# Kernel tuning notes

Measured on AMD Instinct MI355X. Metric: run time of the kernel, lower is better.

The kernel has to match this reference:

```python
import math
import jax
import jax.numpy as jnp
from jax import lax

D_MODEL = 1024
BATCH = 16
SEQ = 256
DEPTH = 2
DEC_BATCH = 2
DEC_SEQ = 1024
PAST_LEN = 256

GRID_W = 64
N_EVEN = (DEPTH + 1) // 2
N_ODD = DEPTH // 2

ATTN_HEADS = 8
ATTN_KV_HEADS = 2
HEAD_DIM = 64
ROPE_THETA = 10000.0
Q_BLOCK = 128
ATTN_Q_DIM = ATTN_HEADS * HEAD_DIM
ATTN_KV_DIM = ATTN_KV_HEADS * HEAD_DIM

SSD_HEADS = 8
SSD_HEAD_DIM = 64
SSD_D_INNER = SSD_HEADS * SSD_HEAD_DIM
SSD_GROUPS = 2
SSD_STATE = 64
SSD_CONV_K = 5
SSD_CHUNK = 128
SSD_CONV_DIM = SSD_D_INNER + 2 * SSD_GROUPS * SSD_STATE

AB_IN_DIM = ATTN_Q_DIM + 2 * ATTN_KV_DIM + SSD_D_INNER + SSD_CONV_DIM + 2 * SSD_HEADS
AB_SPLITS = (ATTN_Q_DIM, ATTN_Q_DIM + ATTN_KV_DIM, ATTN_Q_DIM + 2 * ATTN_KV_DIM,
             ATTN_Q_DIM + 2 * ATTN_KV_DIM + SSD_D_INNER,
             ATTN_Q_DIM + 2 * ATTN_KV_DIM + SSD_D_INNER + SSD_CONV_DIM)
AB_MIX_DIM = ATTN_Q_DIM + SSD_D_INNER

RWKV_HEAD_DIM = 64
RWKV_HEADS = D_MODEL // RWKV_HEAD_DIM
R_DECAY = 64
R_AAA = 64
R_GATE = 128

FFN_DIM = (((8 * D_MODEL + 2) // 3 + 255) // 256) * 256

RMS_EPS = 1e-6
GN_EPS = 64e-5
L2_EPS = 1e-12
F32 = jnp.float32


def rmsnorm(x, g, eps=RMS_EPS):
    xf = x.astype(F32)
    y = xf * lax.rsqrt(jnp.mean(xf * xf, axis=-1, keepdims=True) + eps)
    return (y * g.astype(F32)).astype(x.dtype)


def ada_params(cvec, w, b):
    m = jnp.einsum('...d,de->...e', jax.nn.silu(cvec), w) + b
    return jnp.split(m[..., None, :], 6, axis=-1)


def modulate(h, shift, scale):
    return h * (1 + scale) + shift


def swiglu(h, w_gate, w_up, w_down):
    hid = jax.nn.silu(jnp.einsum('btd,df->btf', h, w_gate)) * jnp.einsum('btd,df->btf', h, w_up)
    return jnp.einsum('btf,fd->btd', hid, w_down)


def grid_rope(n_tokens):
    rows = n_tokens // GRID_W
    row = jnp.repeat(jnp.arange(rows, dtype=F32), GRID_W)
    col = jnp.tile(jnp.arange(GRID_W, dtype=F32), rows)
    n_freq = HEAD_DIM // 4
    inv_freq = ROPE_THETA ** (-jnp.arange(n_freq, dtype=F32) / n_freq)
    ang = jnp.concatenate([row[:, None] * inv_freq, col[:, None] * inv_freq], axis=-1)
    return jnp.cos(ang), jnp.sin(ang)


def apply_rope(x, cos, sin):
    xf = x.astype(F32)
    x1, x2 = jnp.split(xf, 2, axis=-1)
    c = cos[None, :, None, :]
    s = sin[None, :, None, :]
    return jnp.concatenate([x1 * c - x2 * s, x1 * s + x2 * c], axis=-1).astype(x.dtype)


def block_attention(q, k, v):
    b, n, nh, d = q.shape
    kvh = k.shape[2]
    grp = nh // kvh
    nb = n // Q_BLOCK
    qb = jnp.moveaxis(q.reshape(b, nb, Q_BLOCK, kvh, grp, d), 1, 0)
    scale = d ** -0.5

    def one_block(qblk):
        s = jnp.einsum('bqkgd,bskd->bkgqs', qblk, k).astype(F32) * scale
        p = jax.nn.softmax(s, axis=-1).astype(v.dtype)
        return jnp.einsum('bkgqs,bskd->bqkgd', p, v)

    o = lax.map(one_block, qb)
    return jnp.moveaxis(o, 0, 1).reshape(b, n, nh * d)


def centred_dwconv(x, w, b):
    pad = SSD_CONV_K // 2
    n = x.shape[1]
    xp = jnp.pad(x, ((0, 0), (pad, pad), (0, 0)))
    y = b
    for i in range(SSD_CONV_K):
        y = y + xp[:, i:i + n] * w[i]
    return y


def ssd_chunked(x, dt, A, bm, cm, h0):
    b, n, nh, hp = x.shape
    ng, ns = bm.shape[2], bm.shape[3]
    L = SSD_CHUNK
    nc = n // L
    bh = jnp.repeat(bm.astype(F32), nh // ng, axis=2).reshape(b, nc, L, nh, ns)
    ch = jnp.repeat(cm.astype(F32), nh // ng, axis=2).reshape(b, nc, L, nh, ns)
    xdt = (x.astype(F32) * dt[..., None]).reshape(b, nc, L, nh, hp)
    a_cs = jnp.cumsum((dt * A).reshape(b, nc, L, nh), axis=2)
    lower = jnp.tril(jnp.ones((L, L), dtype=bool))[None, None, :, :, None]
    seg = jnp.exp(jnp.where(lower, a_cs[:, :, :, None, :] - a_cs[:, :, None, :, :], -jnp.inf))
    scores = jnp.einsum('bclhn,bcshn->bclsh', ch, bh) * seg
    y_diag = jnp.einsum('bclsh,bcshp->bclhp', scores, xdt)
    decay_end = jnp.exp(a_cs[:, :, -1:, :] - a_cs)
    chunk_states = jnp.einsum('bclhn,bclhp->bchpn', bh * decay_end[..., None], xdt)
    chunk_decay = jnp.exp(a_cs[:, :, -1, :])

    def carry_step(h, inp):
        st, dec = inp
        return h * dec[:, :, None, None] + st, h

    h_final, h_in = lax.scan(carry_step, h0.astype(F32),
                             (jnp.moveaxis(chunk_states, 1, 0), jnp.moveaxis(chunk_decay, 1, 0)))
    h_in = jnp.moveaxis(h_in, 0, 1)
    y_off = jnp.einsum('bclhn,bchpn->bclhp', ch * jnp.exp(a_cs)[..., None], h_in)
    return (y_diag + y_off).reshape(b, n, nh, hp), h_final


def mixer_ab(h, w_in, w_out, q_g, k_g, conv_w, conv_b, dt_bias, a_log, d_skip, ssd_g,
             rope, ctx_k, ctx_v, h0_f, h0_b):
    b, n, _ = h.shape
    proj = jnp.einsum('btd,de->bte', h, w_in)
    q, k, v, z, xbc, dt = jnp.split(proj, AB_SPLITS, axis=-1)
    q = rmsnorm(q.reshape(b, n, ATTN_HEADS, HEAD_DIM), q_g)
    k = rmsnorm(k.reshape(b, n, ATTN_KV_HEADS, HEAD_DIM), k_g)
    v = v.reshape(b, n, ATTN_KV_HEADS, HEAD_DIM)
    if rope is not None:
        q = apply_rope(q, rope[0], rope[1])
        k = apply_rope(k, rope[0], rope[1])
    if ctx_k is None:
        keys, vals = k, v
    else:
        keys = jnp.concatenate([ctx_k.astype(k.dtype), k], axis=1)
        vals = jnp.concatenate([ctx_v.astype(v.dtype), v], axis=1)
    attn = block_attention(q, keys, vals)
    xbc = jax.nn.silu(centred_dwconv(xbc, conv_w, conv_b))
    xs, bm, cm = jnp.split(xbc, [SSD_D_INNER, SSD_D_INNER + SSD_GROUPS * SSD_STATE], axis=-1)
    xs = xs.reshape(b, n, SSD_HEADS, SSD_HEAD_DIM)
    bm = bm.reshape(b, n, SSD_GROUPS, SSD_STATE)
    cm = cm.reshape(b, n, SSD_GROUPS, SSD_STATE)
    dt = jax.nn.softplus(dt.astype(F32).reshape(b, n, 2, SSD_HEADS) + dt_bias.astype(F32))
    A = -jnp.exp(a_log.astype(F32))
    y_f, hf = ssd_chunked(xs, dt[:, :, 0], A[0], bm, cm, h0_f)
    y_b, hb = ssd_chunked(xs[:, ::-1], dt[:, ::-1, 1], A[1], bm[:, ::-1], cm[:, ::-1], h0_b)
    y = y_f + y_b[:, ::-1] + d_skip.astype(F32)[:, None] * xs.astype(F32)
    y = rmsnorm(y.reshape(b, n, SSD_D_INNER) * jax.nn.silu(z.astype(F32)), ssd_g).astype(h.dtype)
    out = jnp.einsum('bte,ed->btd', jnp.concatenate([attn.astype(h.dtype), y], axis=-1), w_out)
    return out, k, v, hf, hb


def centred_shift(x):
    prev = jnp.pad(x, ((0, 0), (1, 0), (0, 0)))[:, :-1]
    nxt = jnp.pad(x, ((0, 0), (0, 1), (0, 0)))[:, 1:]
    return prev - x, nxt - x


def split_heads(t):
    return t.reshape(t.shape[:-1] + (RWKV_HEADS, RWKV_HEAD_DIM))


def rwkv7_scan(r, w, k, v, kk, a, s0):
    def step(S, inp):
        r_t, w_t, k_t, v_t, kk_t, a_t = inp
        sa = jnp.einsum('bhvk,bhk->bhv', S, kk_t)
        S = (S * w_t[:, :, None, :] - sa[..., None] * (kk_t * a_t)[:, :, None, :]
             + v_t[..., None] * k_t[:, :, None, :])
        return S, jnp.einsum('bhvk,bhk->bhv', S, r_t)

    xs = tuple(jnp.moveaxis(t, 1, 0) for t in (r, w, k, v, kk, a))
    s_final, y = lax.scan(step, s0.astype(F32), xs)
    return jnp.moveaxis(y, 0, 1), s_final


def mixer_rwkv(h, mu, w_r, w_k, w_v, w0, w1, w2, a0, a1, a2, g1, g2, k_k, k_a, r_k, ln_g, ln_b, w_o,
               s0_f, s0_b):
    b, n, _ = h.shape
    dp, dn = centred_shift(h)
    xmix = h[:, :, None, :] + dp[:, :, None, :] * mu[0] + dn[:, :, None, :] * mu[1]
    xr, xw, xk, xv, xa, xg = (xmix[:, :, i] for i in range(6))
    r = jnp.einsum('btd,de->bte', xr, w_r).astype(F32)
    k = jnp.einsum('btd,de->bte', xk, w_k).astype(F32)
    v = jnp.einsum('btd,de->bte', xv, w_v).astype(F32)
    wl = w0[:, None, None, :] + jnp.einsum('jbtr,jrd->jbtd', jnp.tanh(jnp.einsum('btd,jdr->jbtr', xw, w1)), w2)
    decay = jnp.exp(-jnp.exp(-jax.nn.softplus(-wl.astype(F32)) - 0.5))
    a = jax.nn.sigmoid((a0[:, None, None, :]
                        + jnp.einsum('jbtr,jrd->jbtd', jnp.einsum('btd,jdr->jbtr', xa, a1), a2)).astype(F32))
    g = jnp.einsum('btr,rd->btd', jax.nn.sigmoid(jnp.einsum('btd,dr->btr', xg, g1)), g2).astype(F32)
    kk = split_heads(k * k_k.astype(F32))
    kk = kk * lax.rsqrt(jnp.sum(kk * kk, axis=-1, keepdims=True) + L2_EPS)
    k_dir = split_heads(k[None] * (1 + (a - 1) * k_a.astype(F32)))
    rh, vh, a_h, w_h = split_heads(r), split_heads(v), split_heads(a), split_heads(decay)
    y_f, s_f = rwkv7_scan(rh, w_h[0], k_dir[0], vh, kk, a_h[0], s0_f)
    y_b, s_b = rwkv7_scan(rh[:, ::-1], w_h[1][:, ::-1], k_dir[1][:, ::-1], vh[:, ::-1], kk[:, ::-1],
                          a_h[1][:, ::-1], s0_b)
    y = y_f + y_b[:, ::-1]
    mean = jnp.mean(y, axis=-1, keepdims=True)
    var = jnp.mean(jnp.square(y - mean), axis=-1, keepdims=True)
# ... rest of the reference not shown
```

## Files before the change

### kernel.hip

```cpp
#include <hip/hip_runtime.h>
#include <cstdio>
#include <cstdint>

#ifndef MK_N_LAUNCHES
#define MK_N_LAUNCHES 1
#endif

#define LAS __attribute__((address_space(3)))
#define GAS __attribute__((address_space(1)))
typedef _Float16 h16;
typedef _Float16 h16x2 __attribute__((ext_vector_type(2)));
typedef _Float16 h16x4 __attribute__((ext_vector_type(4)));
typedef _Float16 h16x8 __attribute__((ext_vector_type(8)));
typedef float f32x4 __attribute__((ext_vector_type(4)));
typedef float f32x2 __attribute__((ext_vector_type(2)));
typedef unsigned u32x4 __attribute__((ext_vector_type(4)));

constexpr int D = 1024, NTOK = 6144, NCTX = 4096, FF = 2816;
constexpr int PROJ_LD = 2176;
constexpr int NPH = 21;
constexpr int NWAVES = 8, NTHREADS = 512;

constexpr size_t MiB = 1u << 20;
constexpr size_t WS_CTL = 0, CTL_ZERO_BYTES = 32768;
// ... 492 lines not shown
        *(h16x8*)(cat + (size_t)row * D + 512 + c0) = o;
    }
}

__device__ __forceinline__ void phase_rwkvmix(const Params& p, const Ctx& c) {
    const int gw = c.bid * NWAVES + c.wave, NGW = c.G * NWAVES, lane = c.lane;
    const float* X = (const float*)(p.ws + WS_X);
    const float* ada = (const float*)(p.ws + WS_ADA);
    const float* g = p.in[I_NMG] + 1024;
    h16* xm = (h16*)(p.ws + WS_XMIX);
    for (int row = gw; row < NTOK; row += NGW) {
        const bool lat = row >= NCTX;
        const int r2 = lat ? row - NCTX : row;
        const int t = lat ? (r2 & 1023) : (r2 & 255), T = lat ? 1024 : 256;
        const float* a = ada + (size_t)(3 + stream_of(row)) * 6144;
        f32x4 h0[4], hp[4], hn[4];
        load_row(X + (size_t)row * D, lane, h0);
        const float r0 = row_rstd(h0);
        const bool hasp = t > 0, hasn = t < T - 1;
        float rp = 0.f, rn = 0.f;
        if (hasp) { load_row(X + (size_t)(row - 1) * D, lane, hp); rp = row_rstd(hp); }
        if (hasn) { load_row(X + (size_t)(row + 1) * D, lane, hn); rn = row_rstd(hn); }
#pragma unroll
        for (int j = 0; j < 4; ++j) {
            const int col = 256 * j + 4 * lane;
            const f32x4 gg = *(const f32x4*)(g + col), sh = *(const f32x4*)(a + col), sc = *(const f32x4*)(a + 1024 + col);
            const f32x4 m = gg * (sc + 1.f);
            const f32x4 hh = h0[j] * r0 * m + sh;
            f32x4 dp = -hh, dn = -hh;
            if (hasp) dp = (hp[j] * rp * m + sh) - hh;
            if (hasn) dn = (hn[j] * rn * m + sh) - hh;
#pragma unroll
            for (int i = 0; i < 6; ++i) {
                const f32x4 m0 = *(const f32x4*)(p.in[I_MU] + i * 1024 + col), m1 = *(const f32x4*)(p.in[I_MU] + (6 + i) * 1024 + col);
                *(h16x4*)(xm + ((size_t)i * NTOK + row) * D + col) = cvt4(hh + dp * m0 + dn * m1);
            }
        }
    }
}

template <int N> __device__ __forceinline__ float dpp_row_shr1(float x) {
    return __builtin_bit_cast(float, __builtin_amdgcn_update_dpp(0x3f800000, __builtin_bit_cast(int, x), 0x110 + N, 0xf, 0xf, false));
}
__device__ __forceinline__ float dpp_bcast15(float x) {
    return __builtin_bit_cast(float, __builtin_amdgcn_update_dpp(0, __builtin_bit_cast(int, x), 0x150 + 15, 0xf, 0xf, false));
}
template <int J> struct TriSolve {
    static __device__ __forceinline__ void run(float (&Tm)[4], const float (&nL)[16]) {
#pragma unroll
        for (int cc = 0; cc < 4; ++cc) { float src_ = Tm[cc]; fmac_bc_safe<J>(Tm[cc], src_, nL[J]); }
        if constexpr (J < 14) TriSolve<J + 1>::run(Tm, nL);
    }
};
__device__ __forceinline__ void phase_rwkvprep(const Params& p, const Ctx& c) {
    const int gw = c.bid * NWAVES + c.wave, NGW = c.G * NWAVES, lane = c.lane;
    const int i = lane & 15, g = lane >> 4;
    LAS unsigned char* scr = c.lds + c.wave * 8192;
    const h16* r16 = (const h16*)(p.ws + WS_R16); const h16* k16 = (const h16*)(p.ws + WS_K16);
    float* bonus = (float*)(p.ws + WS_BONUS);
    for (int item = gw; item < 2 * 384 * 16; item += NGW) {
        const int h = item & 15, rbg = (item >> 4) % 384, dir = item / (16 * 384);
        const int row0 = rbg * 16, row = row0 + (dir ? 15 - i : i);
        h16* dec = (h16*)(p.ws + WS_DEC16) + (size_t)dir * NTOK * D; h16* a16 = (h16*)(p.ws + WS_A16) + (size_t)dir * NTOK * D;
        float kv[16], rv[16], wv[16], av[16];
#pragma unroll
        for (int q = 0; q < 4; ++q) {
            const size_t o = (size_t)row * D + h * 64 + 16 * q + 4 * g;
            const h16x4 k4 = *(const h16x4*)(k16 + o), r4 = *(const h16x4*)(r16 + o), d4 = *(const h16x4*)(dec + o), a4 = *(const h16x4*)(a16 + o);
#pragma unroll
            for (int jj = 0; jj < 4; ++jj) { kv[4 * q + jj] = (float)k4[jj]; rv[4 * q + jj] = (float)r4[jj]; wv[4 * q + jj] = 1.f - (float)d4[jj]; av[4 * q + jj] = (float)a4[jj]; }
        }
        float kap[16], ss = 0.f;
#pragma unroll
        for (int q = 0; q < 4; ++q) {
            const f32x4 kkw = *(const f32x4*)(p.in[I_KKW] + h * 64 + 16 * q + 4 * g);
#pragma unroll
            for (int jj = 0; jj < 4; ++jj) { kap[4 * q + jj] = kv[4 * q + jj] * kkw[jj]; ss += kap[4 * q + jj] * kap[4 * q + jj]; }
        }
        ss = rowsum4(ss);
        const float rn = rsqrtf(ss + 1e-12f);
        float bon = 0.f;
        float beta[16], kt[16];
#pragma unroll
        for (int q = 0; q < 4; ++q) {
            const f32x4 ka4 = *(const f32x4*)(p.in[I_KA] + h * 64 + 16 * q + 4 * g), rk4 = *(const f32x4*)(p.in[I_RK] + h * 64 + 16 * q + 4 * g);
#pragma unroll
            for (int jj = 0; jj < 4; ++jj) {
                const int m = 4 * q + jj;
                kap[m] *= rn; beta[m] = kap[m] * av[m]; kt[m] = kv[m] * (1.f + (av[m] - 1.f) * ka4[jj]);
                bon += rv[m] * kt[m] * rk4[jj];
            }
        }
        bon = rowsum4(bon);
        if (g == 0) bonus[((size_t)dir * NTOK + row) * 16 + h] = bon;
        f32x4 A1 = {0.f, 0.f, 0.f, 0.f}, Lm = A1, N1 = A1, N2 = A1;
        h16 kapo[16], rho[16], kbo[16], bbo[16], kho[16], bho[16];
        float gcv[16];
#pragma unroll
        for (int m = 0; m < 16; ++m) {
            float G = wv[m];
            G *= dpp_row_shr1<1>(G); G *= dpp_row_shr1<2>(G); G *= dpp_row_shr1<4>(G); G *= dpp_row_shr1<8>(G);
            const float Gex = dpp_row_shr1<1>(G), GC = dpp_bcast15(G), rG = __builtin_amdgcn_rcpf(G);
            const float kh = kap[m] * Gex, rh = rv[m] * G, k_h = kt[m] * rG, b_h = beta[m] * rG;
            kapo[m] = (h16)kh; rho[m] = (h16)rh; kbo[m] = (h16)(k_h * GC); bbo[m] = (h16)(b_h * GC); gcv[m] = GC;
            kho[m] = (h16)fminf(fmaxf(k_h, -60000.f), 60000.f); bho[m] = (h16)fminf(fmaxf(b_h, -60000.f), 60000.f);
        }
#pragma unroll
        for (int s = 0; s < 2; ++s) {
            h16x8 ka8, rh8, kh8, bh8;
#pragma unroll
            for (int e = 0; e < 8; ++e) { ka8[e] = kapo[8 * s + e]; rh8[e] = rho[8 * s + e]; kh8[e] = kho[8 * s + e]; bh8[e] = bho[8 * s + e]; }
            A1 = __builtin_amdgcn_mfma_f32_16x16x32_f16(kh8, ka8, A1, 0, 0, 0);
            Lm = __builtin_amdgcn_mfma_f32_16x16x32_f16(bh8, ka8, Lm, 0, 0, 0);
            N1 = __builtin_amdgcn_mfma_f32_16x16x32_f16(kh8, rh8, N1, 0, 0, 0);
            N2 = __builtin_amdgcn_mfma_f32_16x16x32_f16(bh8, rh8, N2, 0, 0, 0);
        }
#pragma unroll
        for (int r = 0; r < 4; ++r) { const int j = 4 * g + r; if (!(j < i)) { A1[r] = 0.f; Lm[r] = 0.f; } if (!(j <= i)) { N1[r] = 0.f; N2[r] = 0.f; } }
        LAS float* Lb = (LAS float*)(scr + 4096);
        *(LAS f32x4*)(Lb + i * 16 + 4 * g) = Lm;
        LAS h16* kbT = (LAS h16*)scr;
#pragma unroll
        for (int m = 0; m < 16; ++m) {
            const int f = m >> 2, kc = 4 * g + (m & 3);
            const int u = ((f * 16 + kc) * 4 + (i >> 2)) * 8 + (i & 3);
            kbT[u] = kbo[m]; kbT[u + 4] = bbo[m];
        }
        asm volatile("s_waitcnt lgkmcnt(0)" ::: "memory");
        float nL[16];
#pragma unroll
        for (int q = 0; q < 4; ++q) { const f32x4 v = *(const LAS f32x4*)(Lb + i * 16 + 4 * q); nL[4 * q] = -v[0]; nL[4 * q + 1] = -v[1]; nL[4 * q + 2] = -v[2]; nL[4 * q + 3] = -v[3]; }
        float Tm[4];
#pragma unroll
        for (int cc = 0; cc < 4; ++cc) Tm[cc] = (i == 4 * g + cc) ? 1.f : 0.f;
        asm volatile("s_nop 1" : "+v"(Tm[0]), "+v"(Tm[1]), "+v"(Tm[2]), "+v"(Tm[3]));
        TriSolve<0>::run(Tm, nL);
        unsigned char* item_o = p.ws + WS_OPS2 + (size_t)item * OPS2_ITEM;
        {
            h16x8 o;
#pragma unroll
            for (int s = 0; s < 2; ++s) {
#pragma unroll
                for (int e = 0; e < 8; ++e) o[e] = kapo[8 * s + e];
                *(h16x8*)(dec + (size_t)(row0 + i) * D + h * 64 + (g * 2 + s) * 8) = o;
#pragma unroll
                for (int e = 0; e < 8; ++e) o[e] = rho[8 * s + e];
                *(h16x8*)(a16 + (size_t)(row0 + i) * D + h * 64 + (g * 2 + s) * 8) = o;
            }
        }
#pragma unroll
        for (int q = 0; q < 4; ++q) *(u32x4*)(item_o + (q * 64 + lane) * 16) = *(const LAS u32x4*)(scr + (q * 64 + lane) * 16);
        *(h16x4*)(item_o + 4096 + (i * 4 + g) * 8) = cvt4(A1);
        { f32x4 t4 = {Tm[0], Tm[1], Tm[2], Tm[3]}; *(h16x4*)(item_o + 4608 + (i * 4 + g) * 8) = cvt4(t4); }
        { h16x8 o; for (int r = 0; r < 4; ++r) { o[r] = (h16)N1[r]; o[4 + r] = (h16)N2[r]; } *(h16x8*)(item_o + 5120 + (i * 4 + g) * 16) = o; }
        if (i == 0) {
#pragma unroll
            for (int q = 0; q < 4; ++q) *(f32x4*)(item_o + 6144 + (16 * q + 4 * g) * 4) = (f32x4){gcv[4 * q], gcv[4 * q + 1], gcv[4 * q + 2], gcv[4 * q + 3]};
        }
        asm volatile("s_waitcnt lgkmcnt(0)" ::: "memory");
    }
}

__device__ __forceinline__ void phase_rwkvpost(const Params& p, const Ctx& c) {
    const int gw = c.bid * NWAVES + c.wave, NGW = c.G * NWAVES, lane = c.lane;
    const h16* y16 = (const h16*)(p.ws + WS_Y16); const h16* v16 = (const h16*)(p.ws + WS_V16); const h16* g16 = (const h16*)(p.ws + WS_G16);
    const float* bonus = (const float*)(p.ws + WS_BONUS);
    h16* hA = (h16*)(p.ws + WS_HA);
    for (int row = gw; row < NTOK; row += NGW) {
        const int c0 = lane * 16;
        float y[16]; float s = 0.f;
#pragma unroll
        for (int e = 0; e < 2; ++e) {
            const h16x8 a = *(const h16x8*)(y16 + (size_t)row * D + c0 + 8 * e), b = *(const h16x8*)(y16 + ((size_t)NTOK + row) * D + c0 + 8 * e);
#pragma unroll
            for (int q = 0; q < 8; ++q) { y[8 * e + q] = (float)a[q] + (float)b[q]; s += y[8 * e + q]; }
        }
        s += __shfl_xor(s, 1); s += __shfl_xor(s, 2);
        const float mean = s * (1.f / 64.f);
        float vs = 0.f;
#pragma unroll
        for (int e = 0; e < 16; ++e) { y[e] -= mean; vs += y[e] * y[e]; }
        vs += __shfl_xor(vs, 1); vs += __shfl_xor(vs, 2);
        const float rstd = rsqrtf(vs * (1.f / 64.f) + 64e-5f);
        const float bon = bonus[row * 16 + (lane >> 2)] + bonus[((size_t)NTOK + row) * 16 + (lane >> 2)];
#pragma unroll
        for (int e = 0; e < 2; ++e) {
            const h16x8 vv = *(const h16x8*)(v16 + (size_t)row * D + c0 + 8 * e), gv = *(const h16x8*)(g16 + (size_t)row * D + c0 + 8 * e);
            h16x8 o;
#pragma unroll
            for (int q = 0; q < 8; ++q) {
                const int cc = c0 + 8 * e + q;
                const float yn = y[8 * e + q] * rstd * p.in[I_LNG][cc] + p.in[I_LNB][cc];
                o[q] = (h16)((yn + bon * (float)vv[q]) * (float)gv[q]);
            }
            *(h16x8*)(hA + (size_t)row * D + c0 + 8 * e) = o;
        }
    }
}

__device__ __forceinline__ void phase_final(const Params& p, const Ctx& c) {
    const int gw = c.bid * NWAVES + c.wave, NGW = c.G * NWAVES;
    const float* X = (const float*)(p.ws + WS_X);
    for (int row = gw; row < NTOK; row += NGW) {
        f32x4 v[4]; load_row(X + (size_t)row * D, c.lane, v);
        const float rstd = row_rstd(v);
#pragma unroll
        for (int j = 0; j < 4; ++j) {
            const int col = 256 * j + 4 * c.lane;
            *(f32x4*)(p.out + O_Y + (size_t)row * D + col) = v[j] * rstd * *(const f32x4*)(p.in[I_FNG] + col);
        }
// ... 215 lines not shown
            for (int fd = 0; fd < 4; ++fd) *(f32x4*)(yo + 16 * fd) = accy[fd];
        }
        {
            const float cd = __expf(acs[127]);
            const int nn = 16 * fn + fr;
#pragma unroll
            for (int e = 0; e < 2; ++e) {
                const int pp = 16 * (fp0 + e) + fr;
                f32x4 st = {0.f, 0.f, 0.f, 0.f};
#pragma unroll
                for (int ks = 0; ks < 4; ++ks) {
                    const h16x8 bf = *(const LAS h16x8*)(BdT + nn * 256 + (((4 * ks + fq) ^ (nn & 15)) << 4));
                    const h16x8 xf = *(const LAS h16x8*)(xdtT + pp * 256 + (((4 * ks + fq) ^ (pp & 15)) << 4));
                    st = __builtin_amdgcn_mfma_f32_16x16x32_f16(bf, xf, st, 0, 0, 0);
                }
                hst[e] = hst[e] * cd + st;
            }
        }
        __syncthreads();
#pragma unroll
        for (int e = 0; e < 2; ++e) {
            const int pp = 16 * (fp0 + e) + fr;
            *(LAS h16x4*)(himg + pp * 128 + (((2 * fn + (fq >> 1)) ^ (pp & 7)) << 4) + (fq & 1) * 8) = cvt4(hst[e]);
        }
    }
#undef SSD_PREFETCH
    if (!lat) {
#pragma unroll
        for (int e = 0; e < 2; ++e) {
            const int pp = 16 * (fp0 + e) + fr, n0 = 16 * fn + 4 * fq;
            *(f32x4*)(p.out + (dir ? O_SSDB : O_SSDF) + sbase + pp * 64 + n0) = hst[e];
        }
    }
    __syncthreads();
}
__device__ __forceinline__ int next_unit(const Params& p, const Ctx& c, int q) {
    volatile LAS int* slot = (volatile LAS int*)(c.lds + LDS_MISC + 64);
    __syncthreads();
    if (c.tid == 0) *slot = (int)atomicAdd((unsigned*)(p.ws + WS_CTL) + 4096 + 64 * q, 1u);
    __syncthreads();
    return *slot;
}
__device__ __forceinline__ void phase_mix0(const Params& p, const Ctx& c, int q) {
    for (int u = next_unit(p, c, q); u < 672 + N_CONV_UNITS; u = next_unit(p, c, q)) {
        if (u >= 672) { if (q == 0) conv_unit(p, c, u - 672); continue; }
        if (u < 32) ssd_unit(p, c, true, u >> 4, (u >> 1) & 7, u & 1);
        else if (u < 160) { const int v = u - 32; attn_unit(p, c, true, v >> 6, (v >> 5) & 1, v & 31); }
        else if (u < 416) { const int v = u - 160; ssd_unit(p, c, false, v >> 4, (v >> 1) & 7, v & 1); }
        else { const int v = u - 416; attn_unit(p, c, false, v >> 4, (v >> 3) & 1, v & 7); }
    }
}

constexpr int RW_SLOT = 12544, RW_NS = 5, RW_PF = 4;
__device__ __forceinline__ void rwkv_unit(const Params& p, const Ctx& c, bool lat, int b, int h) {
    const int lane = c.lane, wave = c.wave;
    const int dir = wave >> 2, q = wave & 3, fr = lane & 15, g = lane >> 4;
    const int T = lat ? 1024 : 256, rowbase = lat ? NCTX + b * 1024 : b * 256, nchunk = T / 16;
    const unsigned char* kapg = p.ws + WS_DEC16 + (size_t)dir * NTOK * D * 2; const unsigned char* rhg = p.ws + WS_A16 + (size_t)dir * NTOK * D * 2;
    const unsigned char* vg = p.ws + WS_V16;
    h16* y16 = (h16*)(p.ws + WS_Y16) + (size_t)dir * NTOK * D;
    LAS unsigned char* ring = c.lds + dir * (RW_NS * RW_SLOT);
    f32x4 St[4];
    const size_t soff = ((size_t)(b * 16 + h) * 64 + 16 * q + fr) * 64 + 4 * g;
#pragma unroll
    for (int f = 0; f < 4; ++f) St[f] = lat ? *(const f32x4*)((dir ? p.in[I_RWB] : p.in[I_RWF]) + soff + 16 * f) : (f32x4){0.f, 0.f, 0.f, 0.f};
    const int e0 = q * 64 + lane;
    auto issue = [&](int ck) {
        const int rbg = (rowbase >> 4) + (dir ? nchunk - 1 - ck : ck), row0 = rbg * 16;
        LAS unsigned char* slot = ring + (ck % RW_NS) * RW_SLOT;
        const unsigned char* item = p.ws + WS_OPS2 + (size_t)((dir * 384 + rbg) * 16 + h) * OPS2_ITEM;
        {
            const int e = e0 & 127, t = e >> 3, pc = e & 7;
            const unsigned char* s_ = (e0 < 128 ? kapg : rhg) + ((size_t)(row0 + t) * D + h * 64) * 2 + pc * 16;
            __builtin_amdgcn_global_load_lds((const unsigned*)s_, (LAS unsigned*)(slot + q * 1024), 16, 0, 0);
        }
        __builtin_amdgcn_global_load_lds((const unsigned*)(item + e0 * 16), (LAS unsigned*)(slot + 4096 + q * 1024), 16, 0, 0);
        {
            const int e = e0;
            const unsigned char* s_;
            if (e < 144) s_ = item + 4096 + e * 16;
            else { const int ve = e - 144, t = ve >> 3, pc = ve & 7; s_ = vg + ((size_t)(row0 + (dir ? 15 - t : t)) * D + h * 64) * 2 + pc * 16; }
            __builtin_amdgcn_global_load_lds((const unsigned*)s_, (LAS unsigned*)(slot + 8192 + q * 1024), 16, 0, 0);
        }
        if (q == 0 && lane < 16) {
            const int ve = 112 + lane, t = ve >> 3, pc = ve & 7;
            const unsigned char* s_ = vg + ((size_t)(row0 + (dir ? 15 - t : t)) * D + h * 64) * 2 + pc * 16;
            __builtin_amdgcn_global_load_lds((const unsigned*)s_, (LAS unsigned*)(slot + 12288), 16, 0, 0);
        }
    };
    __syncthreads();
    for (int ck = 0; ck < RW_PF && ck < nchunk; ++ck) issue(ck);
    for (int ck = 0; ck < nchunk; ++ck) {
        if (ck + RW_PF > nchunk) asm volatile("s_waitcnt vmcnt(0)" ::: "memory");
        else if (q == 0) asm volatile("s_waitcnt vmcnt(12)" ::: "memory");
        else asm volatile("s_waitcnt vmcnt(9)" ::: "memory");
        asm volatile("s_waitcnt lgkmcnt(0)" ::: "memory");
        __builtin_amdgcn_s_barrier();
        asm volatile("" ::: "memory");
        if (ck + RW_PF < nchunk) issue(ck + RW_PF);
        const LAS unsigned char* slot = ring + (ck % RW_NS) * RW_SLOT;
        const int rbg = (rowbase >> 4) + (dir ? nchunk - 1 - ck : ck), row0 = rbg * 16;
        h16x8 Sh[2];
#pragma unroll
        for (int s = 0; s < 2; ++s)
#pragma unroll
            for (int r = 0; r < 4; ++r) { Sh[s][r] = (h16)St[2 * s][r]; Sh[s][4 + r] = (h16)St[2 * s + 1][r]; }
        const h16x8 ka0 = *(const LAS h16x8*)(slot + (fr * 4 + g) * 32), ka1 = *(const LAS h16x8*)(slot + (fr * 4 + g) * 32 + 16);
        const h16x8 rh0 = *(const LAS h16x8*)(slot + 2048 + (fr * 4 + g) * 32), rh1 = *(const LAS h16x8*)(slot + 2048 + (fr * 4 + g) * 32 + 16);
        const h16x4 a1 = *(const LAS h16x4*)(slot + 8192 + (fr * 4 + g) * 8), t4 = *(const LAS h16x4*)(slot + 8704 + (fr * 4 + g) * 8);
        const h16x8 nn = *(const LAS h16x8*)(slot + 9216 + (fr * 4 + g) * 16);
        h16x8 vu, a1op, top;
#pragma unroll
        for (int jj = 0; jj < 4; ++jj) {
            vu[jj] = *(const LAS h16*)(slot + 10496 + (4 * g + jj) * 128 + (16 * q + fr) * 2);
            a1op[jj] = a1[jj]; a1op[4 + jj] = (h16)0.f; top[jj] = t4[jj]; top[4 + jj] = (h16)0.f; vu[4 + jj] = (h16)0.f;
        }
        f32x4 X = {0.f, 0.f, 0.f, 0.f};
        X = __builtin_amdgcn_mfma_f32_16x16x32_f16(ka0, Sh[0], X, 0, 0, 0);
        X = __builtin_amdgcn_mfma_f32_16x16x32_f16(ka1, Sh[1], X, 0, 0, 0);
        X = __builtin_amdgcn_mfma_f32_16x16x32_f16(a1op, vu, X, 0, 0, 0);
        h16x8 xo;
#pragma unroll
        for (int r = 0; r < 4; ++r) { xo[r] = (h16)X[r]; xo[4 + r] = (h16)0.f; }
        f32x4 U = {0.f, 0.f, 0.f, 0.f};
        U = __builtin_amdgcn_mfma_f32_16x16x32_f16(top, xo, U, 0, 0, 0);
#pragma unroll
        for (int r = 0; r < 4; ++r) vu[4 + r] = (h16)(-U[r]);
        f32x4 Y = {0.f, 0.f, 0.f, 0.f};
        Y = __builtin_amdgcn_mfma_f32_16x16x32_f16(rh0, Sh[0], Y, 0, 0, 0);
        Y = __builtin_amdgcn_mfma_f32_16x16x32_f16(rh1, Sh[1], Y, 0, 0, 0);
        Y = __builtin_amdgcn_mfma_f32_16x16x32_f16(nn, vu, Y, 0, 0, 0);
#pragma unroll
        for (int f = 0; f < 4; ++f) {
            const f32x4 gc = *(const LAS f32x4*)(slot + 10240 + (16 * f + 4 * g) * 4);
            const h16x8 kb = *(const LAS h16x8*)(slot + 4096 + ((f * 16 + fr) * 4 + g) * 16);
            St[f] = __builtin_amdgcn_mfma_f32_16x16x32_f16(kb, vu, St[f] * gc, 0, 0, 0);
        }
#pragma unroll
        for (int r = 0; r < 4; ++r) { const int t = 4 * g + r; y16[(size_t)(row0 + (dir ? 15 - t : t)) * D + h * 64 + 16 * q + fr] = (h16)Y[r]; }
    }
    if (!lat) {
#pragma unroll
        for (int f = 0; f < 4; ++f) *(f32x4*)(p.out + (dir ? O_RWB : O_RWF) + soff + 16 * f) = St[f];
    }
    asm volatile("s_waitcnt vmcnt(0) lgkmcnt(0)" ::: "memory");
    __syncthreads();
}
__device__ __forceinline__ void phase_rwkvscan(const Params& p, const Ctx& c, int qn) {
    for (int u = next_unit(p, c, qn); u < 288; u = next_unit(p, c, qn)) {
        if (u < 32) rwkv_unit(p, c, true, u >> 4, u & 15);
        else { const int v = u - 32; rwkv_unit(p, c, false, v >> 4, v & 15); }
    }
}

__device__ __forceinline__ const float* ada_chunk(const Params& p, int layer, int row, int chunk) {
    return (const float*)(p.ws + WS_ADA) + (size_t)(layer * 3 + stream_of(row)) * 6144 + chunk * 1024;
}
__device__ __forceinline__ void phase_gemm_inproj(const Params& p, const Ctx& c) {
    float* proj = (float*)(p.ws + WS_PROJ);
    const float* rc = (const float*)(p.ws + WS_ROPE); const float* rs = rc + 32768;
    const int fr = c.lane & 15, fq = c.lane >> 4, wm = c.wave >> 1, wn = c.wave & 1;
    for (int u = c.bid; u < 24 * 17; u += c.G) {
        const int pm = u % 24, pn = u / 24;
        GemmTile g{(const h16*)(p.ws + WS_HA), D, (const h16*)(p.ws + WS_WIN), D, D, pm * 256, pn * 128};
        f32x4 acc[4][4]; gemm_tile<256>(c, g, acc);
        if (pn >= 6) {
#pragma unroll
            for (int i = 0; i < 4; ++i)
#pragma unroll
                for (int j = 0; j < 4; ++j)
                    *(f32x4*)(proj + (size_t)(g.m0 + wm * 64 + 16 * i + fr) * PROJ_LD + g.n0 + wn * 64 + 16 * j + 4 * fq) = acc[i][j];
            continue;
        }
#pragma unroll
        for (int i = 0; i < 4; ++i) {
            const int row = g.m0 + wm * 64 + 16 * i + fr;
            const bool lat = row >= NCTX;
            const int r2 = lat ? row - NCTX : row;
            const int b = lat ? (r2 >> 10) : (r2 >> 8), t = lat ? (r2 & 1023) : (r2 & 255);
            if (pn < 5) {
                float ss = 0.f;
#pragma unroll
                for (int j = 0; j < 4; ++j) ss += acc[i][j][0] * acc[i][j][0] + acc[i][j][1] * acc[i][j][1] + acc[i][j][2] * acc[i][j][2] + acc[i][j][3] * acc[i][j][3];
                ss = rowsum4(ss);
                const float rstd = rsqrtf(ss * (1.f / 64.f) + 1e-6f);
                const float* gw_ = (pn < 4) ? p.in[I_QG] : p.in[I_KG];
                f32x4 xn[4];
#pragma unroll
                for (int j = 0; j < 4; ++j) xn[j] = acc[i][j] * rstd * *(const f32x4*)(gw_ + 16 * j + 4 * fq);
                if (lat) {
#pragma unroll
                    for (int j = 0; j < 2; ++j) {
                        const f32x4 cs = *(const f32x4*)(rc + t * 32 + 16 * j + 4 * fq), sn = *(const f32x4*)(rs + t * 32 + 16 * j + 4 * fq);
                        const f32x4 x1 = xn[j], x2 = xn[j + 2];
                        xn[j] = x1 * cs - x2 * sn; xn[j + 2] = x1 * sn + x2 * cs;
                    }
                }
                if (pn < 4) {
                    h16* q16 = (h16*)(p.ws + WS_Q16) + (size_t)row * 512 + (2 * pn + wn) * 64 + 4 * fq;
#pragma unroll
                    for (int j = 0; j < 4; ++j) *(h16x4*)(q16 + 16 * j) = cvt4(xn[j] * 0.125f);
                } else {
                    h16* kd = lat ? (h16*)(p.ws + WS_K16L) + ((size_t)(b * 2 + wn) * 1280 + 256 + t) * 64 + 4 * fq
                                  : (h16*)(p.ws + WS_K16C) + ((size_t)(b * 2 + wn) * 256 + t) * 64 + 4 * fq;
// ... 86 lines not shown
#pragma unroll
        for (int i = 0; i < 4; ++i) {
            const int row = g.m0 + wm * 64 + 16 * i + fr;
#pragma unroll
            for (int j = 0; j < 4; ++j) {
                const int col = g.n0 + wn * 64 + 16 * j + 4 * fq;
                f32x4 v = acc[i][j];
                if (pn < 24) *(h16x4*)((h16*)(p.ws + (pn < 8 ? WS_R16 : pn < 16 ? WS_K16 : WS_V16)) + (size_t)row * D + (col & 1023)) = cvt4(v);
                else {
                    if (pn == 24) { for (int r = 0; r < 4; ++r) v[r] = 2.f * sigmoid_f(2.f * v[r]) - 1.f; }
                    else if (pn == 26) { for (int r = 0; r < 4; ++r) v[r] = sigmoid_f(v[r]); }
                    *(h16x4*)(lora + (size_t)row * 384 + col - 3072) = cvt4(v);
                }
            }
        }
    }
}
__device__ __forceinline__ void phase_gemm_lora2(const Params& p, const Ctx& c) {
    const h16* lora = (const h16*)(p.ws + WS_LORA16);
    h16* dec16 = (h16*)(p.ws + WS_DEC16); h16* a16 = (h16*)(p.ws + WS_A16); h16* g16 = (h16*)(p.ws + WS_G16);
    const int fr = c.lane & 15, fq = c.lane >> 4, wm = c.wave >> 1, wn = c.wave & 1;
    for (int u = c.bid; u < 24 * 40; u += c.G) {
        const int pm = u % 24, pn = u / 24, gq = pn >> 3, n0 = (pn & 7) * 128;
        const int K = gq < 4 ? 64 : 128;
        const h16* A = lora + (gq < 2 ? 64 * gq : gq < 4 ? 128 + 64 * (gq - 2) : 256);
        const h16* Bt = gq < 2 ? (const h16*)(p.ws + WS_W2T) + (size_t)gq * 65536 : gq < 4 ? (const h16*)(p.ws + WS_A2T) + (size_t)(gq - 2) * 65536 : (const h16*)(p.ws + WS_G2T);
        GemmTile g{A, 384, Bt, K, K, pm * 256, n0};
        f32x4 acc[4][4]; gemm_tile<256>(c, g, acc);
#pragma unroll
        for (int i = 0; i < 4; ++i) {
            const int row = g.m0 + wm * 64 + 16 * i + fr;
#pragma unroll
            for (int j = 0; j < 4; ++j) {
                const int col = n0 + wn * 64 + 16 * j + 4 * fq;
                f32x4 v = acc[i][j];
                if (gq < 2) {
                    const f32x4 w0 = *(const f32x4*)(p.in[I_W0] + gq * 1024 + col);
                    for (int r = 0; r < 4; ++r) { const float wl = w0[r] + v[r]; const float uu = 0.60653066f * sigmoid_f(wl); v[r] = 1.f - __expf(-uu); }
                    *(h16x4*)(dec16 + ((size_t)gq * NTOK + row) * D + col) = cvt4(v);
                } else if (gq < 4) {
                    const f32x4 a0 = *(const f32x4*)(p.in[I_A0] + (gq - 2) * 1024 + col);
                    for (int r = 0; r < 4; ++r) v[r] = sigmoid_f(a0[r] + v[r]);
                    *(h16x4*)(a16 + ((size_t)(gq - 2) * NTOK + row) * D + col) = cvt4(v);
                } else *(h16x4*)(g16 + (size_t)row * D + col) = cvt4(v);
            }
        }
    }
}

#ifdef ONLY_PHASE
#define PH_ON(k) ((k) == ONLY_PHASE)
#else
#define PH_ON(k) true
#endif
#ifndef REP_MASK
#define REP_MASK 0u
#endif
#define NREP(k) (((REP_MASK >> (k)) & 1u) ? 2 : 1)
#define PHASE(k, call) do { if (PH_ON(k) && lo <= (k) && (k) < hi) { _Pragma("unroll") for (int rep = NREP(k) - 1; rep >= 0; --rep) { const bool dry = rep > 0; (void)dry; call; if ((k) + 1 < hi || dry) xcd_barrier(bar); } } } while (0)

__global__ void __launch_bounds__(NTHREADS, 2) mk_fwd(Params p) {
    extern __shared__ __attribute__((aligned(16))) unsigned char lds_raw[];
    Ctx c;
    c.lds = (LAS unsigned char*)lds_raw;
    c.tid = threadIdx.x; c.lane = c.tid & 63; c.wave = __builtin_amdgcn_readfirstlane(c.tid >> 6);
    c.bid = blockIdx.x; c.G = gridDim.x;
    volatile LAS unsigned* misc = (volatile LAS unsigned*)(c.lds + LDS_MISC);
    if (c.tid < 64) misc[c.tid] = 0u;
    __syncthreads();
    const int lo = p.ph_lo, hi = p.ph_hi;
    XcdBarrier bar; bar.bar = (unsigned*)(p.ws + WS_CTL); bar.x = 0; bar.st = nullptr;
    if (hi - lo > 1) bar = xcd_barrier_post((unsigned*)(p.ws + WS_CTL), misc + 8);
    PHASE(0, phase0(p, c));
    PHASE(1, phase_normmod(p, c, true, p.in[I_NMG], 0, 0, 1));
    PHASE(2, phase_gemm_inproj(p, c));
    PHASE(3, phase_postproj(p, c));
    PHASE(4, phase_mix0(p, c, dry ? 2 : 0));
    PHASE(5, phase_ssdcombine(p, c));
    PHASE(6, phase_gemm_res(p, c, (const h16*)(p.ws + WS_CAT), D, (const h16*)(p.ws + WS_WOUT), D, 0, 2, true, dry, true));
    PHASE(8, phase_gemm_gu(p, c, 0));
    PHASE(9, phase_gemm_res(p, c, (const h16*)(p.ws + WS_HID), FF, (const h16*)(p.ws + WS_WDN), FF, 0, 5, false, dry, false));
    PHASE(10, phase_rwkvmix(p, c));
    PHASE(11, phase_gemm_rkv(p, c));
    PHASE(12, phase_gemm_lora2(p, c));
    PHASE(13, phase_rwkvprep(p, c));
    PHASE(14, phase_rwkvscan(p, c, dry ? 3 : 1));
    PHASE(15, phase_rwkvpost(p, c));
    PHASE(16, phase_gemm_res(p, c, (const h16*)(p.ws + WS_HA), D, (const h16*)(p.ws + WS_WO), D, 1, 2, false, dry, true));
    PHASE(18, phase_gemm_gu(p, c, 1));
    PHASE(19, phase_gemm_res(p, c, (const h16*)(p.ws + WS_HID), FF, (const h16*)(p.ws + WS_WDN) + (size_t)1024 * 2816, FF, 1, 5, false, dry, false));
    PHASE(20, phase_final(p, c));
}

extern "C" void kernel_launch(void* const* d_in, const int* in_sizes, int n_in, void* d_out, int out_size, void* d_ws, size_t ws_size, hipStream_t stream) {
    static int grid = 0;
    if (grid == 0) {
        if (n_in != 46 || ws_size < WS_END) { fprintf(stderr, "kernel_launch: unexpected n_in %d or ws_size %zu\n", n_in, ws_size); grid = -1; return; }
        int dev = 0, cus = 0, per_cu = 0;
        (void)hipGetDevice(&dev);
        (void)hipDeviceGetAttribute(&cus, hipDeviceAttributeMultiprocessorCount, dev);
        if (hipFuncSetAttribute((const void*)mk_fwd, hipFuncAttributeMaxDynamicSharedMemorySize, LDS_BYTES) != hipSuccess) { fprintf(stderr, "kernel_launch: hipFuncSetAttribute failed\n"); grid = -1; return; }
        if (hipOccupancyMaxActiveBlocksPerMultiprocessor(&per_cu, (const void*)mk_fwd, NTHREADS, LDS_BYTES) != hipSuccess || per_cu < 1) { fprintf(stderr, "kernel_launch: occupancy query says %d\n", per_cu); }
        (void)hipGetLastError();
        grid = cus;
    }
    if (grid < 0) return;
    (void)hipMemsetAsync((char*)d_ws + WS_CTL, 0, CTL_ZERO_BYTES, stream);
    Params p{};
    for (int i = 0; i < 46; ++i) p.in[i] = (const float*)d_in[i];
    p.out = (float*)d_out; p.ws = (unsigned char*)d_ws;
#if MK_N_LAUNCHES == 1
    p.ph_lo = 0; p.ph_hi = NPH;
    hipLaunchKernelGGL(mk_fwd, dim3(grid), dim3(NTHREADS), LDS_BYTES, stream, p);
#else
    for (int ph = 0; ph < NPH; ++ph) { p.ph_lo = ph; p.ph_hi = ph + 1; hipLaunchKernelGGL(mk_fwd, dim3(grid), dim3(NTHREADS), LDS_BYTES, stream, p); }
#endif
}
```

Before: 998.7 us.

## Split latent RWKV scan units by direction and prefetch rwkvprep inputs across items

The latent RWKV scan work units are split per direction (64 latent units instead of 32), so the four latent-direction waves run on separate blocks. The waves of the other direction idle through matching barriers. In rwkvprep, each wave now keeps a fixed head, hoists the per-head weight vectors out of the loop, and software-prefetches the next item's k/r/decay/a loads. Dry-run and ablation plumbing (P13_ST, ABL_MODE) is also added for timing experiments. Splitting by direction is meant to shorten the critical path of the long latent scans, at the cost of half-idle blocks on those units.

```diff
diff --git a/kernel.hip b/kernel.hip
--- a/kernel.hip
+++ b/kernel.hip
@@ -568,28 +568,41 @@
         if constexpr (J < 14) TriSolve<J + 1>::run(Tm, nL);
     }
 };
-__device__ __forceinline__ void phase_rwkvprep(const Params& p, const Ctx& c) {
+#define P13_ST(T_, ptr_, val_) do { T_ v__ = (val_); if (dry) asm volatile("" :: "v"(v__)); else *(T_*)(ptr_) = v__; } while (0)
+__device__ __forceinline__ void phase_rwkvprep(const Params& p, const Ctx& c, bool dry) {
     const int gw = c.bid * NWAVES + c.wave, NGW = c.G * NWAVES, lane = c.lane;
     const int i = lane & 15, g = lane >> 4;
     LAS unsigned char* scr = c.lds + c.wave * 8192;
     const h16* r16 = (const h16*)(p.ws + WS_R16); const h16* k16 = (const h16*)(p.ws + WS_K16);
     float* bonus = (float*)(p.ws + WS_BONUS);
-    for (int item = gw; item < 2 * 384 * 16; item += NGW) {
-        const int h = item & 15, rbg = (item >> 4) % 384, dir = item / (16 * 384);
+    const int h = gw & 15, npair = 2 * 384, pstep = NGW >> 4;
+    f32x4 kkw4[4], ka4v[4], rk4v[4];
+#pragma unroll
+    for (int q = 0; q < 4; ++q) {
+        kkw4[q] = *(const f32x4*)(p.in[I_KKW] + h * 64 + 16 * q + 4 * g); ka4v[q] = *(const f32x4*)(p.in[I_KA] + h * 64 + 16 * q + 4 * g); rk4v[q] = *(const f32x4*)(p.in[I_RK] + h * 64 + 16 * q + 4 * g);
+    }
+    h16x4 nk4[4], nr4[4], nd4[4], na4[4];
+#define P13_LOAD(pi_) do { const int rbg_ = (pi_) % 384, dir_ = (pi_) / 384, row_ = rbg_ * 16 + (dir_ ? 15 - i : i); \
+        const h16* dec_ = (const h16*)(p.ws + WS_DEC16) + (size_t)dir_ * NTOK * D; const h16* a16_ = (const h16*)(p.ws + WS_A16) + (size_t)dir_ * NTOK * D; \
+        _Pragma("unroll") for (int q_ = 0; q_ < 4; ++q_) { const size_t o_ = (size_t)row_ * D + h * 64 + 16 * q_ + 4 * g; \
+            nk4[q_] = *(const h16x4*)(k16 + o_); nr4[q_] = *(const h16x4*)(r16 + o_); nd4[q_] = *(const h16x4*)(dec_ + o_); na4[q_] = *(const h16x4*)(a16_ + o_); } } while (0)
+    if ((gw >> 4) < npair) P13_LOAD(gw >> 4);
+    for (int pi = gw >> 4; pi < npair; pi += pstep) {
+        const int rbg = pi % 384, dir = pi / 384, item = (dir * 384 + rbg) * 16 + h;
         const int row0 = rbg * 16, row = row0 + (dir ? 15 - i : i);
         h16* dec = (h16*)(p.ws + WS_DEC16) + (size_t)dir * NTOK * D; h16* a16 = (h16*)(p.ws + WS_A16) + (size_t)dir * NTOK * D;
         float kv[16], rv[16], wv[16], av[16];
 #pragma unroll
         for (int q = 0; q < 4; ++q) {
-            const size_t o = (size_t)row * D + h * 64 + 16 * q + 4 * g;
-            const h16x4 k4 = *(const h16x4*)(k16 + o), r4 = *(const h16x4*)(r16 + o), d4 = *(const h16x4*)(dec + o), a4 = *(const h16x4*)(a16 + o);
-#pragma unroll
-            for (int jj = 0; jj < 4; ++jj) { kv[4 * q + jj] = (float)k4[jj]; rv[4 * q + jj] = (float)r4[jj]; wv[4 * q + jj] = 1.f - (float)d4[jj]; av[4 * q + jj] = (float)a4[jj]; }
-        }
+            asm volatile("" : "+v"(nk4[q]), "+v"(nr4[q]), "+v"(nd4[q]), "+v"(na4[q]));
+#pragma unroll
+            for (int jj = 0; jj < 4; ++jj) { kv[4 * q + jj] = (float)nk4[q][jj]; rv[4 * q + jj] = (float)nr4[q][jj]; wv[4 * q + jj] = 1.f - (float)nd4[q][jj]; av[4 * q + jj] = (float)na4[q][jj]; }
+        }
+        { const int pn_ = (pi + pstep < npair) ? pi + pstep : pi; P13_LOAD(pn_); }
         float kap[16], ss = 0.f;
 #pragma unroll
         for (int q = 0; q < 4; ++q) {
-            const f32x4 kkw = *(const f32x4*)(p.in[I_KKW] + h * 64 + 16 * q + 4 * g);
+            const f32x4 kkw = kkw4[q];
 #pragma unroll
             for (int jj = 0; jj < 4; ++jj) { kap[4 * q + jj] = kv[4 * q + jj] * kkw[jj]; ss += kap[4 * q + jj] * kap[4 * q + jj]; }
         }
@@ -599,7 +612,7 @@
         float beta[16], kt[16];
 #pragma unroll
         for (int q = 0; q < 4; ++q) {
-            const f32x4 ka4 = *(const f32x4*)(p.in[I_KA] + h * 64 + 16 * q + 4 * g), rk4 = *(const f32x4*)(p.in[I_RK] + h * 64 + 16 * q + 4 * g);
+            const f32x4 ka4 = ka4v[q], rk4 = rk4v[q];
 #pragma unroll
             for (int jj = 0; jj < 4; ++jj) {
                 const int m = 4 * q + jj;
@@ -608,7 +621,7 @@
             }
         }
         bon = rowsum4(bon);
-        if (g == 0) bonus[((size_t)dir * NTOK + row) * 16 + h] = bon;
+        if (g == 0) P13_ST(float, bonus + ((size_t)dir * NTOK + row) * 16 + h, bon);
         f32x4 A1 = {0.f, 0.f, 0.f, 0.f}, Lm = A1, N1 = A1, N2 = A1;
         h16 kapo[16], rho[16], kbo[16], bbo[16], kho[16], bho[16];
         float gcv[16];
@@ -658,20 +671,20 @@
             for (int s = 0; s < 2; ++s) {
 #pragma unroll
                 for (int e = 0; e < 8; ++e) o[e] = kapo[8 * s + e];
-                *(h16x8*)(dec + (size_t)(row0 + i) * D + h * 64 + (g * 2 + s) * 8) = o;
+                P13_ST(h16x8, dec + (size_t)(row0 + i) * D + h * 64 + (g * 2 + s) * 8, o);
 #pragma unroll
                 for (int e = 0; e < 8; ++e) o[e] = rho[8 * s + e];
-                *(h16x8*)(a16 + (size_t)(row0 + i) * D + h * 64 + (g * 2 + s) * 8) = o;
-            }
-        }
-#pragma unroll
-        for (int q = 0; q < 4; ++q) *(u32x4*)(item_o + (q * 64 + lane) * 16) = *(const LAS u32x4*)(scr + (q * 64 + lane) * 16);
-        *(h16x4*)(item_o + 4096 + (i * 4 + g) * 8) = cvt4(A1);
-        { f32x4 t4 = {Tm[0], Tm[1], Tm[2], Tm[3]}; *(h16x4*)(item_o + 4608 + (i * 4 + g) * 8) = cvt4(t4); }
-        { h16x8 o; for (int r = 0; r < 4; ++r) { o[r] = (h16)N1[r]; o[4 + r] = (h16)N2[r]; } *(h16x8*)(item_o + 5120 + (i * 4 + g) * 16) = o; }
+                P13_ST(h16x8, a16 + (size_t)(row0 + i) * D + h * 64 + (g * 2 + s) * 8, o);
+            }
+        }
+#pragma unroll
+        for (int q = 0; q < 4; ++q) P13_ST(u32x4, item_o + (q * 64 + lane) * 16, *(const LAS u32x4*)(scr + (q * 64 + lane) * 16));
+        P13_ST(h16x4, item_o + 4096 + (i * 4 + g) * 8, cvt4(A1));
+        { f32x4 t4 = {Tm[0], Tm[1], Tm[2], Tm[3]}; P13_ST(h16x4, item_o + 4608 + (i * 4 + g) * 8, cvt4(t4)); }
+        { h16x8 o; for (int r = 0; r < 4; ++r) { o[r] = (h16)N1[r]; o[4 + r] = (h16)N2[r]; } P13_ST(h16x8, item_o + 5120 + (i * 4 + g) * 16, o); }
         if (i == 0) {
 #pragma unroll
-            for (int q = 0; q < 4; ++q) *(f32x4*)(item_o + 6144 + (16 * q + 4 * g) * 4) = (f32x4){gcv[4 * q], gcv[4 * q + 1], gcv[4 * q + 2], gcv[4 * q + 3]};
+            for (int q = 0; q < 4; ++q) P13_ST(f32x4, item_o + 6144 + (16 * q + 4 * g) * 4, ((f32x4){gcv[4 * q], gcv[4 * q + 1], gcv[4 * q + 2], gcv[4 * q + 3]}));
         }
         asm volatile("s_waitcnt lgkmcnt(0)" ::: "memory");
     }
@@ -993,10 +1006,17 @@
 }
 
 constexpr int RW_SLOT = 12544, RW_NS = 5, RW_PF = 4;
-__device__ __forceinline__ void rwkv_unit(const Params& p, const Ctx& c, bool lat, int b, int h) {
+template <int ABL>
+__device__ __forceinline__ void rwkv_unit(const Params& p, const Ctx& c, bool lat, int b, int h, int dirsel) {
     const int lane = c.lane, wave = c.wave;
-    const int dir = wave >> 2, q = wave & 3, fr = lane & 15, g = lane >> 4;
+    const int dir = dirsel >= 0 ? dirsel : (wave >> 2), q = wave & 3, fr = lane & 15, g = lane >> 4;
     const int T = lat ? 1024 : 256, rowbase = lat ? NCTX + b * 1024 : b * 256, nchunk = T / 16;
+    if (dirsel >= 0 && wave >= 4) {
+        __syncthreads();
+        for (int ck = 0; ck < nchunk; ++ck) { if (ABL != 2) __builtin_amdgcn_s_barrier(); }
+        __syncthreads();
+        return;
+    }
     const unsigned char* kapg = p.ws + WS_DEC16 + (size_t)dir * NTOK * D * 2; const unsigned char* rhg = p.ws + WS_A16 + (size_t)dir * NTOK * D * 2;
     const unsigned char* vg = p.ws + WS_V16;
     h16* y16 = (h16*)(p.ws + WS_Y16) + (size_t)dir * NTOK * D;
@@ -1030,15 +1050,15 @@
         }
     };
     __syncthreads();
-    for (int ck = 0; ck < RW_PF && ck < nchunk; ++ck) issue(ck);
+    if (ABL != 1 && ABL != 2) for (int ck = 0; ck < RW_PF && ck < nchunk; ++ck) issue(ck);
     for (int ck = 0; ck < nchunk; ++ck) {
         if (ck + RW_PF > nchunk) asm volatile("s_waitcnt vmcnt(0)" ::: "memory");
         else if (q == 0) asm volatile("s_waitcnt vmcnt(12)" ::: "memory");
         else asm volatile("s_waitcnt vmcnt(9)" ::: "memory");
         asm volatile("s_waitcnt lgkmcnt(0)" ::: "memory");
-        __builtin_amdgcn_s_barrier();
+        if (ABL != 2) __builtin_amdgcn_s_barrier();
         asm volatile("" ::: "memory");
-        if (ck + RW_PF < nchunk) issue(ck + RW_PF);
+        if (ABL != 1 && ABL != 2) if (ck + RW_PF < nchunk) issue(ck + RW_PF);
         const LAS unsigned char* slot = ring + (ck % RW_NS) * RW_SLOT;
         const int rbg = (rowbase >> 4) + (dir ? nchunk - 1 - ck : ck), row0 = rbg * 16;
         h16x8 Sh[2];
@@ -1078,7 +1098,7 @@
             St[f] = __builtin_amdgcn_mfma_f32_16x16x32_f16(kb, vu, St[f] * gc, 0, 0, 0);
         }
 #pragma unroll
-        for (int r = 0; r < 4; ++r) { const int t = 4 * g + r; y16[(size_t)(row0 + (dir ? 15 - t : t)) * D + h * 64 + 16 * q + fr] = (h16)Y[r]; }
+        for (int r = 0; r < 4; ++r) if (ABL == 3) asm volatile("" :: "v"(Y[r])); else { const int t = 4 * g + r; y16[(size_t)(row0 + (dir ? 15 - t : t)) * D + h * 64 + 16 * q + fr] = (h16)Y[r]; }
     }
     if (!lat) {
 #pragma unroll
@@ -1087,10 +1107,11 @@
     asm volatile("s_waitcnt vmcnt(0) lgkmcnt(0)" ::: "memory");
     __syncthreads();
 }
+template <int ABL>
 __device__ __forceinline__ void phase_rwkvscan(const Params& p, const Ctx& c, int qn) {
-    for (int u = next_unit(p, c, qn); u < 288; u = next_unit(p, c, qn)) {
-        if (u < 32) rwkv_unit(p, c, true, u >> 4, u & 15);
-        else { const int v = u - 32; rwkv_unit(p, c, false, v >> 4, v & 15); }
+    for (int u = next_unit(p, c, qn); u < 320; u = next_unit(p, c, qn)) {
+        if (u < 64) rwkv_unit<ABL>(p, c, true, u >> 5, (u >> 1) & 15, u & 1);
+        else { const int v = u - 64; rwkv_unit<ABL>(p, c, false, v >> 4, v & 15, -1); }
     }
 }
 
@@ -1283,6 +1304,9 @@
 #define PH_ON(k) ((k) == ONLY_PHASE)
 #else
 #define PH_ON(k) true
+#endif
+#ifndef ABL_MODE
+#define ABL_MODE 0
 #endif
 #ifndef REP_MASK
 #define REP_MASK 0u
@@ -1314,8 +1338,8 @@
     PHASE(10, phase_rwkvmix(p, c));
     PHASE(11, phase_gemm_rkv(p, c));
     PHASE(12, phase_gemm_lora2(p, c));
-    PHASE(13, phase_rwkvprep(p, c));
-    PHASE(14, phase_rwkvscan(p, c, dry ? 3 : 1));
+    PHASE(13, phase_rwkvprep(p, c, dry));
+    PHASE(14, if (dry) phase_rwkvscan<ABL_MODE>(p, c, 3); else phase_rwkvscan<0>(p, c, 1));
     PHASE(15, phase_rwkvpost(p, c));
     PHASE(16, phase_gemm_res(p, c, (const h16*)(p.ws + WS_HA), D, (const h16*)(p.ws + WS_WO), D, 1, 2, false, dry, true));
     PHASE(18, phase_gemm_gu(p, c, 1));
```

Measured after the change: 981.0 us. No clear change (-1.8%).
